# Performance work log

Measured on AMD Instinct MI355X. Metric: run time of the kernel, lower is better.

## Reference

```python
"""Hybrid autoregressive decoder trunk: interleaved RG-LRU (Hawk/Griffin) and mLSTM (xLSTM) layers.

Each layer: macaron half-step SwiGLU FFN -> [token mixer head groups || 4-head cross-attention into memory]
from ONE combined input projection, concatenated, ONE output projection -> macaron half-step SwiGLU FFN.
Layer l uses mixer (l mod 2): 0 = RG-LRU, 1 = mLSTM. Final RMSNorm.

Inputs: x (BATCH, SEQ, D_MODEL) float32, mem (BATCH, MEM_LEN, D_MODEL) float32, per-layer parameters.
Output: (BATCH, SEQ, D_MODEL).
"""
import jax, jax.numpy as jnp
from jax import lax

D_MODEL = 1024
BATCH = 8
SEQ = 2048
DEPTH = 4

MEM_LEN = 256
N_MIXERS = 2
MIX_WIDTH = 3 * D_MODEL // 2
XA_HEADS = 4
XA_HEAD_DIM = D_MODEL // 8
XA_WIDTH = XA_HEADS * XA_HEAD_DIM
IN_WIDTH = 2 * MIX_WIDTH + XA_WIDTH
OUT_WIDTH = MIX_WIDTH + XA_WIDTH
CONV_WIDTH = 4
LRU_BLOCKS = 8
LRU_BS = MIX_WIDTH // LRU_BLOCKS
LRU_C = 8.0
ML_HEADS = 4
ML_HEAD_DIM = MIX_WIDTH // ML_HEADS
ML_QKV_BS = 4
ML_QKV_BLOCKS = MIX_WIDTH // ML_QKV_BS
ML_CHUNK = 64
D_FF = ((8 * D_MODEL // 3 + 127) // 128) * 128
N_A = (DEPTH + 1) // 2
N_B = DEPTH // 2
EPS = 1e-6


F32 = jnp.float32


def _rmsnorm(x, g):
    xf = x.astype(F32)
    y = xf * lax.rsqrt(jnp.mean(xf * xf, axis=-1, keepdims=True) + EPS)
    return (y * g.astype(F32)).astype(x.dtype)


def _swiglu(x, w_gate, w_up, w_down):
    return (jax.nn.silu(x @ w_gate) * (x @ w_up)) @ w_down


def _causal_dwconv(x, w, b):
    k_w, s = w.shape[0], x.shape[1]
    xp = jnp.pad(x, ((0, 0), (k_w - 1, 0), (0, 0)))
    y = b + xp[:, 0:s] * w[0]
    for j in range(1, k_w):
        y = y + xp[:, j:j + s] * w[j]
    return y


def _block_diag(x, w):
    b, s, _ = x.shape
    n, bi, bo = w.shape
    y = jnp.einsum('bsni,nio->bsno', x.reshape(b, s, n, bi), w)
    return y.reshape(b, s, n * bo)


def _rg_lru(x, w_r, b_r, w_i, b_i, lam):
    xf = x.astype(F32)
    r = jax.nn.sigmoid((_block_diag(x, w_r) + b_r).astype(F32))
    gi = jax.nn.sigmoid((_block_diag(x, w_i) + b_i).astype(F32))
    log_a = -LRU_C * r * jax.nn.softplus(-lam.astype(F32))
    a = jnp.exp(log_a)
    u = jnp.sqrt(-jnp.expm1(2.0 * log_a)) * (gi * xf)

    def combine(e1, e2):
        a1, b1 = e1
        a2, b2 = e2
        return a1 * a2, a2 * b1 + b2

    _, h = lax.associative_scan(combine, (a, u), axis=1)
    return h.astype(x.dtype)


def _mlstm_chunkwise(q, k, v, log_i, log_f):
    b, s, h, dh = q.shape
    nc = s // ML_CHUNK

    def to_chunks(t):
        return jnp.moveaxis(t.reshape(b, nc, ML_CHUNK, h, dh), (1, 3), (0, 2))

    def gate_chunks(t):
        return t.reshape(b, nc, ML_CHUNK, h).transpose(1, 0, 3, 2)

    causal = jnp.tril(jnp.ones((ML_CHUNK, ML_CHUNK), dtype=bool))

    def step(carry, inp):
        c_s, n_s, m = carry
        qc, kc, vc, ic, fc = inp
        bcum = jnp.cumsum(fc, axis=-1)
        dmat = bcum[..., :, None] - bcum[..., None, :] + ic[..., None, :]
        dmat = jnp.where(causal, dmat, -jnp.inf)
        inter = bcum + m[..., None]
        m_t = jnp.maximum(inter, jnp.max(dmat, axis=-1))
        w_intra = jnp.exp(dmat - m_t[..., None])
        w_inter = jnp.exp(inter - m_t)
        sc = jnp.einsum('bhtd,bhsd->bhts', qc, kc) * w_intra
        num = jnp.einsum('bhts,bhsd->bhtd', sc, vc) + w_inter[..., None] * jnp.einsum('bhvk,bhtk->bhtv', c_s, qc)
        den = jnp.sum(sc, axis=-1) + w_inter * jnp.einsum('bhk,bhtk->bht', n_s, qc)
        h_out = num / jnp.maximum(jnp.abs(den), jnp.exp(-m_t))[..., None]
        b_last = bcum[..., -1]
        g = b_last[..., None] - bcum + ic
        m_new = jnp.maximum(b_last + m, jnp.max(g, axis=-1))
        w_s = jnp.exp(g - m_new[..., None])
        decay = jnp.exp(b_last + m - m_new)
        c_new = decay[..., None, None] * c_s + jnp.einsum('bhsv,bhsk->bhvk', vc * w_s[..., None], kc)
        n_new = decay[..., None] * n_s + jnp.einsum('bhs,bhsk->bhk', w_s, kc)
        return (c_new, n_new, m_new), h_out

    init = (jnp.zeros((b, h, dh, dh), F32), jnp.zeros((b, h, dh), F32), jnp.zeros((b, h), F32))
    _, hs = lax.scan(step, init, (to_chunks(q), to_chunks(k), to_chunks(v), gate_chunks(log_i), gate_chunks(log_f)))
    return hs.transpose(1, 0, 3, 2, 4).reshape(b, s, h, dh)


def _lru_mixer(main, gate, conv_w, conv_b, w_r, b_r, w_i, b_i, lam):
    xc = _causal_dwconv(main, conv_w, conv_b)
    return _rg_lru(xc, w_r, b_r, w_i, b_i, lam) * jax.nn.gelu(gate, approximate=True)


def _mlstm_mixer(main, gate, conv_w, conv_b, w_q, w_k, w_v, w_gates, b_gates, ln_g, skip):
    b, s, _ = main.shape
    xc = jax.nn.silu(_causal_dwconv(main, conv_w, conv_b))
    q = _block_diag(xc, w_q)
    k = _block_diag(xc, w_k)
    v = _block_diag(main, w_v)
    g = (jnp.concatenate([q, k, v], axis=-1) @ w_gates + b_gates).astype(F32)
    log_i = g[..., :ML_HEADS]
    log_f = jax.nn.log_sigmoid(g[..., ML_HEADS:])

    def heads(t):
        return t.astype(F32).reshape(b, s, ML_HEADS, ML_HEAD_DIM)

    h = _mlstm_chunkwise(heads(q), heads(k) * (ML_HEAD_DIM ** -0.5), heads(v), log_i, log_f)
    mu = jnp.mean(h, axis=-1, keepdims=True)
    var = jnp.mean(jnp.square(h - mu), axis=-1, keepdims=True)
    h = ((h - mu) * lax.rsqrt(var + EPS)).reshape(b, s, MIX_WIDTH) * ln_g.astype(F32)
    h = h.astype(main.dtype)
    return (h + skip * xc) * jax.nn.silu(gate)


def _cross_attn(qx, mem_n, w_mem_kv):
    b, s, _ = qx.shape
    k_m, v_m = jnp.split(mem_n @ w_mem_kv, 2, axis=-1)
    q = qx.reshape(b, s, XA_HEADS, XA_HEAD_DIM).astype(F32)
    k_m = k_m.reshape(b, -1, XA_HEADS, XA_HEAD_DIM).astype(F32)
    v_m = v_m.reshape(b, -1, XA_HEADS, XA_HEAD_DIM).astype(F32)
    sc = jnp.einsum('bshd,bmhd->bhsm', q, k_m) * (XA_HEAD_DIM ** -0.5)
    p = jax.nn.softmax(sc, axis=-1)
    o = jnp.einsum('bhsm,bmhd->bshd', p, v_m)
    return o.reshape(b, s, XA_WIDTH).astype(qx.dtype)


def setup_inputs(seed: int = 0) -> dict:
    key = jax.random.key(seed)
    it = iter(jax.random.split(key, 40))

    def normal(shape, fan_in):
        return jax.random.normal(next(it), shape, F32) * (fan_in ** -0.5)

    def gain(shape):
        return 1.0 + 0.02 * jax.random.normal(next(it), shape, F32)

    def bias(shape, scale=0.02):
        return scale * jax.random.normal(next(it), shape, F32)

    u = jax.random.uniform(next(it), (N_A, MIX_WIDTH), F32, minval=0.9, maxval=0.999)
    a0 = u ** (1.0 / LRU_C)
    lru_lambda = jnp.log(a0) - jnp.log1p(-a0)
    b_ig = bias((N_B, ML_HEADS), 0.1)
    b_fg = jnp.linspace(3.0, 6.0, ML_HEADS, dtype=F32)[None, :] + bias((N_B, ML_HEADS), 0.01)

    return {
        'x': normal((BATCH, SEQ, D_MODEL), 1),
        'mem': normal((BATCH, MEM_LEN, D_MODEL), 1),
        'ffn1_norm': gain((DEPTH, D_MODEL)),
        'ffn1_w_gate': normal((DEPTH, D_MODEL, D_FF), D_MODEL),
        'ffn1_w_up': normal((DEPTH, D_MODEL, D_FF), D_MODEL),
        'ffn1_w_down': normal((DEPTH, D_FF, D_MODEL), D_FF),
        'mix_norm': gain((DEPTH, D_MODEL)),
        'w_in': normal((DEPTH, D_MODEL, IN_WIDTH), D_MODEL),
        'mem_norm': gain((DEPTH, D_MODEL)),
        'w_mem_kv': normal((DEPTH, D_MODEL, 2 * XA_WIDTH), D_MODEL),
        'w_out': normal((DEPTH, OUT_WIDTH, D_MODEL), OUT_WIDTH),
        'ffn2_norm': gain((DEPTH, D_MODEL)),
        'ffn2_w_gate': normal((DEPTH, D_MODEL, D_FF), D_MODEL),
        'ffn2_w_up': normal((DEPTH, D_MODEL, D_FF), D_MODEL),
        'ffn2_w_down': normal((DEPTH, D_FF, D_MODEL), D_FF),
        'lru_conv_w': normal((N_A, CONV_WIDTH, MIX_WIDTH), CONV_WIDTH),
        'lru_conv_b': bias((N_A, MIX_WIDTH)),
        'lru_w_r': normal((N_A, LRU_BLOCKS, LRU_BS, LRU_BS), LRU_BS),
        'lru_b_r': bias((N_A, MIX_WIDTH)),
        'lru_w_i': normal((N_A, LRU_BLOCKS, LRU_BS, LRU_BS), LRU_BS),
        'lru_b_i': bias((N_A, MIX_WIDTH)),
        'lru_lambda': lru_lambda,
        'ml_conv_w': normal((N_B, CONV_WIDTH, MIX_WIDTH), CONV_WIDTH),
        'ml_conv_b': bias((N_B, MIX_WIDTH)),
        'ml_w_q': normal((N_B, ML_QKV_BLOCKS, ML_QKV_BS, ML_QKV_BS), ML_QKV_BS),
        'ml_w_k': normal((N_B, ML_QKV_BLOCKS, ML_QKV_BS, ML_QKV_BS), ML_QKV_BS),
        'ml_w_v': normal((N_B, ML_QKV_BLOCKS, ML_QKV_BS, ML_QKV_BS), ML_QKV_BS),
        'ml_w_gates': normal((N_B, 3 * MIX_WIDTH, 2 * ML_HEADS), 3 * MIX_WIDTH),
        'ml_b_gates': jnp.concatenate([b_ig, b_fg], axis=-1),
        'ml_ln_g': gain((N_B, MIX_WIDTH)),
        'ml_skip': gain((N_B, MIX_WIDTH)),
        'final_norm': gain((D_MODEL,)),
    }


def reference(x, mem, ffn1_norm, ffn1_w_gate, ffn1_w_up, ffn1_w_down, mix_norm, w_in, mem_norm, w_mem_kv, w_out,
              ffn2_norm, ffn2_w_gate, ffn2_w_up, ffn2_w_down, lru_conv_w, lru_conv_b, lru_w_r, lru_b_r, lru_w_i,
              lru_b_i, lru_lambda, ml_conv_w, ml_conv_b, ml_w_q, ml_w_k, ml_w_v, ml_w_gates, ml_b_gates, ml_ln_g,
              ml_skip, final_norm):
    h = x
    for l in range(DEPTH):
        h = h + 0.5 * _swiglu(_rmsnorm(h, ffn1_norm[l]), ffn1_w_gate[l], ffn1_w_up[l], ffn1_w_down[l])
        u = _rmsnorm(h, mix_norm[l]) @ w_in[l]
        main = u[..., :MIX_WIDTH]
        gate = u[..., MIX_WIDTH:2 * MIX_WIDTH]
        qx = u[..., 2 * MIX_WIDTH:]
        j = l // N_MIXERS
        if l % N_MIXERS == 0:
            y = _lru_mixer(main, gate, lru_conv_w[j], lru_conv_b[j], lru_w_r[j], lru_b_r[j], lru_w_i[j],
                           lru_b_i[j], lru_lambda[j])
        else:
            y = _mlstm_mixer(main, gate, ml_conv_w[j], ml_conv_b[j], ml_w_q[j], ml_w_k[j], ml_w_v[j],
                             ml_w_gates[j], ml_b_gates[j], ml_ln_g[j], ml_skip[j])
        xa = _cross_attn(qx, _rmsnorm(mem, mem_norm[l]), w_mem_kv[l])
        h = h + jnp.concatenate([y, xa], axis=-1) @ w_out[l]
        h = h + 0.5 * _swiglu(_rmsnorm(h, ffn2_norm[l]), ffn2_w_gate[l], ffn2_w_up[l], ffn2_w_down[l])
    return _rmsnorm(h, final_norm)
```

## Files before the change

### kernel.hip

```cpp
#include <hip/hip_runtime.h>
#include <hip/hip_cooperative_groups.h>
#include <cstdio>
namespace cg = cooperative_groups;

#define PROBE_ML2_REP 1
#define LAS __attribute__((address_space(3)))
typedef unsigned short bf16_t;
typedef short bf16x8 __attribute__((ext_vector_type(8)));
typedef short s16x4 __attribute__((ext_vector_type(4)));
typedef float f32x4 __attribute__((ext_vector_type(4)));
typedef unsigned u32x4 __attribute__((ext_vector_type(4)));
typedef unsigned u32x2 __attribute__((ext_vector_type(2)));
typedef LAS unsigned char* lds_t;

constexpr int T_ = 16384, D_ = 1024, SEQ_ = 2048, NB_ = 8, FF_ = 2816, MIXW = 1536, INW = 3584, OUTW = 2048, MEMT = 2048;
constexpr float EPS_ = 1e-6f;
constexpr int NTHR = 512;
constexpr int LDS_BYTES = 152 * 1024;

constexpr size_t SZ_GU = (size_t)5632 * 1024 * 2, SZ_DN = (size_t)1024 * 2816 * 2, SZ_IN = (size_t)3584 * 1024 * 2, SZ_KV = (size_t)1024 * 1024 * 2, SZ_OUT = (size_t)1024 * 2048 * 2;
constexpr size_t WL_GU1 = 0, WL_D1 = WL_GU1 + SZ_GU, WL_IN = WL_D1 + SZ_DN, WL_KV = WL_IN + SZ_IN, WL_OUT = WL_KV + SZ_KV, WL_GU2 = WL_OUT + SZ_OUT, WL_D2 = WL_GU2 + SZ_GU, WL_LAYER = WL_D2 + SZ_DN;
constexpr size_t WS_WB = 0;
constexpr size_t WS_U = WS_WB + 4 * WL_LAYER;
constexpr size_t WS_XC = WS_U + (size_t)T_ * INW * 2;
// ... 439 lines not shown
        if (tid < 384) { float A = 1.f, Hh = 0.f;
#pragma unroll
            for (int i = 0; i < 16; ++i) { const int t = 16 * sg + i; const float a = lds_ld<float>(L, AAo + (t * 48 + ch) * 4), uu = lds_ld<float>(L, UUo + (t * 48 + ch) * 4); Hh = a * Hh + uu; A *= a; }
            lds_st<float>(L, SEGo + (sg * 48 + ch) * 4, A); lds_st<float>(L, SEGo + 1536 + (sg * 48 + ch) * 4, Hh); }
        __syncthreads();
        if (tid < 384) { float h = lds_ld<float>(L, CARo + ((ck & 1) * 48 + ch) * 4);
            for (int s2 = 0; s2 < sg; ++s2) h = lds_ld<float>(L, SEGo + (s2 * 48 + ch) * 4) * h + lds_ld<float>(L, SEGo + 1536 + (s2 * 48 + ch) * 4);
#pragma unroll
            for (int i = 0; i < 16; ++i) { const int t = 16 * sg + i; const float a = lds_ld<float>(L, AAo + (t * 48 + ch) * 4), uu = lds_ld<float>(L, UUo + (t * 48 + ch) * 4); h = a * h + uu; lds_st<float>(L, UUo + (t * 48 + ch) * 4, h); }
            if (sg == 7) lds_st<float>(L, CARo + (((ck + 1) & 1) * 48 + ch) * 4, h); }
        __syncthreads();
#pragma unroll
        for (int k = 0; k < 2; ++k) { const int e = tid + NTHR * k;
            if (e < 128 * 6) { const int t = e / 6, c8 = e % 6;
                const f32x4 h0 = lds_ld<f32x4>(L, UUo + (t * 48 + 8 * c8) * 4), h1 = lds_ld<f32x4>(L, UUo + (t * 48 + 8 * c8 + 4) * 4);
                bf16_t* gp = U + (size_t)(b * SEQ_ + t0 + t) * INW + MIXW + n * 192 + 48 * q4 + 8 * c8; const u32x4 g = gpre[k];
                u32x4 w; w.x = cvt_pk_bf16(h0[0] * gelu_tanh_(bflo(g.x)), h0[1] * gelu_tanh_(bfhi(g.x))); w.y = cvt_pk_bf16(h0[2] * gelu_tanh_(bflo(g.y)), h0[3] * gelu_tanh_(bfhi(g.y)));
                w.z = cvt_pk_bf16(h1[0] * gelu_tanh_(bflo(g.z)), h1[1] * gelu_tanh_(bfhi(g.z))); w.w = cvt_pk_bf16(h1[2] * gelu_tanh_(bflo(g.w)), h1[3] * gelu_tanh_(bfhi(g.w)));
                st16_sc1(gp, w); } }
    }
}

__device__ __forceinline__ void xattn_item(CP& p, int item, lds_t L) {
    constexpr int KMo = 0, VMo = 69632;
    int tid_ = threadIdx.x; asm volatile("" : "+v"(tid_)); const int tid = tid_, lane = tid & 63, wid = tid >> 6, fr = lane & 15, fq = lane >> 4;
    const int slotx_ = item >> 3, pairx_ = (item & 7) * 4 + (slotx_ >> 4), b = pairx_ >> 2, hx = pairx_ & 3, qt = slotx_ & 15;
    bf16_t* U = (bf16_t*)(p.ws + WS_U); const bf16_t* KV = (const bf16_t*)(p.ws + WS_KVM);
    __syncthreads();
    for (int e = tid; e < 4096; e += NTHR) { const int key = e >> 4, ch = e & 15; const bf16_t* src = KV + (size_t)(b * 256 + key) * 1024 + hx * 128 + ch * 8;
        lds_st<u32x4>(L, KMo + key * 272 + ch * 16, *(const u32x4*)src); lds_st<u32x4>(L, VMo + key * 288 + ch * 16, *(const u32x4*)(src + 512)); }
    bf16_t* qrow = U + (size_t)(b * SEQ_ + qt * 128 + 16 * wid + fr) * INW + 2 * MIXW + hx * 128;
    bf16x8 Bq[4];
#pragma unroll
    for (int ks = 0; ks < 4; ++ks) Bq[ks] = *(const bf16x8*)(qrow + 32 * ks + 8 * fq);
    __syncthreads();
    f32x4 S[16];
#pragma unroll
    for (int kt = 0; kt < 16; ++kt) { f32x4 a = (f32x4){0.f, 0.f, 0.f, 0.f};
#pragma unroll
        for (int ks = 0; ks < 4; ++ks) a = MFMA16(lds_ld<bf16x8>(L, KMo + (16 * kt + fr) * 272 + (32 * ks + 8 * fq) * 2), Bq[ks], a);
        S[kt] = a; }
    float mx = -3.0e38f;
#pragma unroll
    for (int kt = 0; kt < 16; ++kt)
#pragma unroll
        for (int j = 0; j < 4; ++j) mx = fmaxf(mx, S[kt][j]);
    mx = fmaxf(mx, __shfl_xor(mx, 16)); mx = fmaxf(mx, __shfl_xor(mx, 32));
    const float sc = 0.08838834764831845f; float lsum = 0.f;
#pragma unroll
    for (int kt = 0; kt < 16; ++kt)
#pragma unroll
        for (int j = 0; j < 4; ++j) { const float e = __expf((S[kt][j] - mx) * sc); S[kt][j] = e; lsum += e; }
    lsum += __shfl_xor(lsum, 16); lsum += __shfl_xor(lsum, 32);
    f32x4 O[8];
#pragma unroll
    for (int dt = 0; dt < 8; ++dt) O[dt] = (f32x4){0.f, 0.f, 0.f, 0.f};
#pragma unroll
    for (int i = 0; i < 8; ++i) { const bf16x8 bp = pack8(S[2 * i], S[2 * i + 1]);
#pragma unroll
        for (int dt = 0; dt < 8; ++dt) { const int o0 = VMo + (32 * i + 4 * fq + (fr >> 2)) * 288 + (16 * dt + 4 * (fr & 3)) * 2;
#ifdef DBG_NOTR
            u32x4 af;
            { unsigned e[8];
#pragma unroll
              for (int j = 0; j < 8; ++j) { const int key = 32 * i + (j < 4 ? 4 * fq + j : 16 + 4 * fq + (j - 4)); e[j] = lds_ld<bf16_t>(L, VMo + key * 288 + (16 * dt + fr) * 2); }
              af.x = e[0] | (e[1] << 16); af.y = e[2] | (e[3] << 16); af.z = e[4] | (e[5] << 16); af.w = e[6] | (e[7] << 16); }
            (void)o0; O[dt] = MFMA16(__builtin_bit_cast(bf16x8, af), bp, O[dt]); } }
#else
            O[dt] = MFMA16(tr_pair(L, o0, o0 + 16 * 288), bp, O[dt]); } }
#endif
    float inv = frcp_(lsum);
#ifdef DBG_IDENT
    { const u32x4 q0 = __builtin_bit_cast(u32x4, Bq[0]);
#pragma unroll
      for (int dt = 0; dt < 8; ++dt) { O[dt][0] = bflo(q0.x) + dt; O[dt][1] = bfhi(q0.x); O[dt][2] = bflo(q0.y); O[dt][3] = bfhi(q0.y); } inv = 1.0f; }
#endif
#pragma unroll
    for (int dt = 0; dt < 8; ++dt) { u32x2 w; w.x = cvt_pk_bf16(O[dt][0] * inv, O[dt][1] * inv); w.y = cvt_pk_bf16(O[dt][2] * inv, O[dt][3] * inv);
        *(u32x2*)(qrow + 16 * dt + 4 * fq) = w; }
}

__device__ __forceinline__ void ml1_item(CP& p, int jl, int item, lds_t L) {
    int tid_ = threadIdx.x; asm volatile("" : "+v"(tid_)); const int tid = tid_, lane = tid & 63, wid = tid >> 6;
    const bf16_t* U = (const bf16_t*)(p.ws + WS_U); bf16_t* XC = (bf16_t*)(p.ws + WS_XC); float* G = (float*)(p.ws + WS_G);
    const int j = tid < 384 ? tid : 0;
    float cw[4][4], cb[4], Wx[4][8], Wm[4][8];
    {
#pragma unroll
        for (int k = 0; k < 4; ++k)
#pragma unroll
            for (int c = 0; c < 4; ++c) cw[k][c] = p.in[22][(size_t)jl * 4 * MIXW + (size_t)k * MIXW + 4 * j + c];
#pragma unroll
        for (int c = 0; c < 4; ++c) cb[c] = p.in[23][jl * MIXW + 4 * j + c];
        const float* wq = p.in[24] + ((size_t)jl * 384 + j) * 16; const float* wk = p.in[25] + ((size_t)jl * 384 + j) * 16; const float* wv = p.in[26] + ((size_t)jl * 384 + j) * 16;
        const float* Wg = p.in[27] + (size_t)jl * 4608 * 8;
#pragma unroll
        for (int i = 0; i < 4; ++i)
#pragma unroll
            for (int g = 0; g < 8; ++g) { Wx[i][g] = 0.f; Wm[i][g] = 0.f; }
#pragma unroll 1
        for (int o = 0; o < 4; ++o) {
            float gq[8], gk[8], gv[8];
#pragma unroll
            for (int g = 0; g < 8; ++g) { gq[g] = Wg[(size_t)(4 * j + o) * 8 + g]; gk[g] = Wg[(size_t)(MIXW + 4 * j + o) * 8 + g]; gv[g] = Wg[(size_t)(2 * MIXW + 4 * j + o) * 8 + g]; }
#pragma unroll
            for (int i = 0; i < 4; ++i) { const float a = wq[i * 4 + o], bk = wk[i * 4 + o], cv = wv[i * 4 + o];
#pragma unroll
                for (int g = 0; g < 8; ++g) { Wx[i][g] += a * gq[g] + bk * gk[g]; Wm[i][g] += cv * gv[g]; } } }
    }
    const int r0 = item * 64, tm0 = r0 % SEQ_;
    float x3[4], x2[4], x1[4], x0[4];
    auto ldx = [&](int row, float* x) { const u32x2 raw = *(const u32x2*)(U + (size_t)row * INW + 4 * j); x[0] = bflo(raw.x); x[1] = bfhi(raw.x); x[2] = bflo(raw.y); x[3] = bfhi(raw.y); };
#pragma unroll
    for (int c = 0; c < 4; ++c) { x3[c] = 0.f; x2[c] = 0.f; x1[c] = 0.f; }
    if (tm0 > 0) { ldx(r0 - 3, x3); ldx(r0 - 2, x2); ldx(r0 - 1, x1); }
    for (int tb = 0; tb < 8; ++tb) {
        __syncthreads();
        if (tid < 384) {
            u32x2 xraw[8];
#pragma unroll
            for (int tt = 0; tt < 8; ++tt) xraw[tt] = *(const u32x2*)(U + (size_t)(r0 + tb * 8 + tt) * INW + 4 * j);
#pragma unroll
            for (int tt = 0; tt < 8; ++tt) { const int row = r0 + tb * 8 + tt; x0[0] = bflo(xraw[tt].x); x0[1] = bfhi(xraw[tt].x); x0[2] = bflo(xraw[tt].y); x0[3] = bfhi(xraw[tt].y); float xc[4];
#pragma unroll
                for (int c = 0; c < 4; ++c) xc[c] = siluf_(cb[c] + cw[0][c] * x3[c] + cw[1][c] * x2[c] + cw[2][c] * x1[c] + cw[3][c] * x0[c]);
                u32x2 w; w.x = cvt_pk_bf16(xc[0], xc[1]); w.y = cvt_pk_bf16(xc[2], xc[3]); *(u32x2*)(XC + (size_t)row * MIXW + 4 * j) = w;
#pragma unroll
                for (int g = 0; g < 8; ++g) { float s = 0.f;
#pragma unroll
                    for (int i = 0; i < 4; ++i) s += xc[i] * Wx[i][g] + x0[i] * Wm[i][g];
                    lds_st<float>(L, ((tt * 8 + g) * 388 + tid) * 4, s); }
#pragma unroll
                for (int c = 0; c < 4; ++c) { x3[c] = x2[c]; x2[c] = x1[c]; x1[c] = x0[c]; } }
        }
        __syncthreads();
        {
            const int row = tid >> 3, part = tid & 7; float s = 0.f;
#pragma unroll
            for (int i = 0; i < 12; ++i) { const f32x4 v = lds_ld<f32x4>(L, (row * 388 + part * 48 + 4 * i) * 4); s += (v[0] + v[1]) + (v[2] + v[3]); }
            s += __shfl_xor(s, 1); s += __shfl_xor(s, 2); s += __shfl_xor(s, 4);
            if (part == 0) { const int g = row & 7; const float v = s + p.in[28][jl * 8 + g]; G[(size_t)(r0 + tb * 8 + (row >> 3)) * 8 + g] = g < 4 ? v : -softplusf_(-v); }
        }
    }
}

__device__ __forceinline__ void ml2_item(CP& p, int jl, int item, lds_t L) {
    constexpr int QIo = 0, KIo = 50176, VIo = 100352, PTo = 109568, WQKo = 118784, WVo = 131072, SCo = 132096, NSo = 134144, OXo = 0;
    constexpr int IBo = SCo, MTo = SCo + 256, WIo = SCo + 512, EMo = SCo + 768, WSo = SCo + 1024, DNo = SCo + 1280, NQo = SCo + 1536, MIo = SCo + 1792;
    int tid_ = threadIdx.x; asm volatile("" : "+v"(tid_)); const int tid = tid_, lane = tid & 63, wid = tid >> 6, fr = lane & 15, fq = lane >> 4;
    const int slot_ = item >> 3, pair_ = (item & 7) * 4 + slot_ / 6, b = pair_ >> 2, hh = pair_ & 3, vb = slot_ % 6;
    const int vt = wid & 3, kh = wid >> 2;
    const bf16_t* U = (const bf16_t*)(p.ws + WS_U); const bf16_t* XC = (const bf16_t*)(p.ws + WS_XC); const float* G = (const float*)(p.ws + WS_G); bf16_t* HO = (bf16_t*)(p.ws + WS_HOUT);
    __syncthreads();
    for (int idx = tid; idx < 3072; idx += NTHR) { const int jb = idx >> 5, e = idx & 31; const size_t bo = ((size_t)jl * 384 + hh * 96 + jb) * 16;
        lds_st<float>(L, WQKo + idx * 4, e < 16 ? p.in[24][bo + e] : p.in[25][bo + e - 16]); }
    if (tid < 256) lds_st<float>(L, WVo + tid * 4, p.in[26][((size_t)jl * 384 + hh * 96 + vb * 16 + (tid >> 4)) * 16 + (tid & 15)]);
    if (tid < 384) lds_st<float>(L, NSo + tid * 4, 0.f);
    f32x4 CT[12];
#pragma unroll
    for (int i = 0; i < 12; ++i) CT[i] = (f32x4){0.f, 0.f, 0.f, 0.f};
    float m_cur = 0.f;
    const int cg = tid % 48, rg = (tid / 48) & 7;
    u32x4 pre[4]; float pli = 0.f, plf = 0.f;
    if (tid < 384) {
#pragma unroll
        for (int it = 0; it < 4; ++it) pre[it] = *(const u32x4*)(XC + (size_t)(b * SEQ_ + rg * 8 + it) * MIXW + hh * 384 + 8 * cg);
    }
    if (wid == 0) { pli = G[(size_t)(b * SEQ_ + lane) * 8 + hh]; plf = G[(size_t)(b * SEQ_ + lane) * 8 + 4 + hh]; }
    for (int c = 0; c < 32; ++c) {
        const int r0 = b * SEQ_ + 64 * c;
        __syncthreads();
        if (wid == 0) {
            const float li = pli, lf = plf;
            float bc = lf;
#pragma unroll
            for (int d = 1; d < 64; d <<= 1) { const float v = __shfl_up(bc, d); if (lane >= d) bc += v; }
            const float ib = li - bc; float pm = ib;
#pragma unroll
            for (int d = 1; d < 64; d <<= 1) { const float v = __shfl_up(pm, d); if (lane >= d) pm = fmaxf(pm, v); }
            const float Mt = fmaxf(m_cur, pm), M63 = __shfl(Mt, 63), bl = __shfl(bc, 63);
            lds_st<float>(L, IBo + lane * 4, ib); lds_st<float>(L, MTo + lane * 4, Mt); lds_st<float>(L, WIo + lane * 4, __expf(m_cur - Mt)); lds_st<float>(L, EMo + lane * 4, __expf(-(bc + Mt)));
            lds_st<float>(L, WSo + lane * 4, __expf(ib - M63)); lds_st<float>(L, DNo + lane * 4, 0.f);
            if (lane == 0) { lds_st<float>(L, MIo, __expf(m_cur - M63)); lds_st<float>(L, MIo + 4, bl + M63); }
        }
        if (tid < 384) {
            u32x4 late[4];
#pragma unroll
            for (int it = 0; it < 4; ++it) late[it] = *(const u32x4*)(XC + (size_t)(r0 + rg * 8 + 4 + it) * MIXW + hh * 384 + 8 * cg);
#pragma unroll
            for (int bk = 0; bk < 2; ++bk) {
                f32x4 wqv[4], wkv[4];
#pragma unroll
                for (int i = 0; i < 4; ++i) { wqv[i] = lds_ld<f32x4>(L, WQKo + (2 * cg + bk) * 128 + i * 16); wkv[i] = lds_ld<f32x4>(L, WQKo + (2 * cg + bk) * 128 + 64 + i * 16); }
#pragma unroll
                for (int it = 0; it < 8; ++it) { const int t = rg * 8 + it; const u32x4 raw = it < 4 ? pre[it] : late[it - 4];
                    const unsigned w0 = bk ? raw.z : raw.x, w1 = bk ? raw.w : raw.y;
                    const float x0 = bflo(w0), x1 = bfhi(w0), x2 = bflo(w1), x3 = bfhi(w1);
                    const f32x4 aq = wqv[0] * x0 + wqv[1] * x1 + wqv[2] * x2 + wqv[3] * x3;
                    const f32x4 ak = (wkv[0] * x0 + wkv[1] * x1 + wkv[2] * x2 + wkv[3] * x3) * 0.05103103630798288f;
                    u32x2 qw, kw; qw.x = cvt_pk_bf16(aq[0], aq[1]); qw.y = cvt_pk_bf16(aq[2], aq[3]); kw.x = cvt_pk_bf16(ak[0], ak[1]); kw.y = cvt_pk_bf16(ak[2], ak[3]);
                    lds_st<u32x2>(L, QIo + t * 784 + cg * 16 + bk * 8, qw); lds_st<u32x2>(L, KIo + t * 784 + cg * 16 + bk * 8, kw);
                    if ((it & 1) == 1) __builtin_amdgcn_sched_barrier(0); }
            }
        } else {
#pragma unroll 4
            for (int it = 0; it < 8; ++it) { const int e = (tid - 384) + 128 * it, t = e >> 4, jb = e & 15;
                const u32x2 raw = *(const u32x2*)(U + (size_t)(r0 + t) * INW + hh * 384 + vb * 64 + 4 * jb);
                const float x[4] = {bflo(raw.x), bfhi(raw.x), bflo(raw.y), bfhi(raw.y)};
                f32x4 av = lds_ld<f32x4>(L, WVo + jb * 64) * x[0];
#pragma unroll
                for (int i = 1; i < 4; ++i) av = av + lds_ld<f32x4>(L, WVo + jb * 64 + i * 16) * x[i];
                u32x2 w; w.x = cvt_pk_bf16(av[0], av[1]); w.y = cvt_pk_bf16(av[2], av[3]); lds_st<u32x2>(L, VIo + t * 144 + jb * 8, w); }
        }
        __syncthreads();
        const float decay = lds_ld<float>(L, MIo), m_new = lds_ld<float>(L, MIo + 4);
        {
            const int tt = wid & 3, hf = wid >> 2;
            f32x4 s0 = (f32x4){0.f, 0.f, 0.f, 0.f}, s1 = s0;
            const bool do0 = (2 * hf) <= tt, do1 = (2 * hf + 1) <= tt;
            if (do0) {
#pragma unroll
                for (int ks = 0; ks < 12; ++ks) { const bf16x8 bq = lds_ld<bf16x8>(L, QIo + (16 * tt + fr) * 784 + (32 * ks + 8 * fq) * 2);
                    s0 = MFMA16(lds_ld<bf16x8>(L, KIo + (32 * hf + fr) * 784 + (32 * ks + 8 * fq) * 2), bq, s0);
                    if (do1) s1 = MFMA16(lds_ld<bf16x8>(L, KIo + (32 * hf + 16 + fr) * 784 + (32 * ks + 8 * fq) * 2), bq, s1);
                    if ((ks & 3) == 3) __builtin_amdgcn_sched_barrier(0); } }
            const int t = 16 * tt + fr; const float Mt = lds_ld<float>(L, MTo + t * 4); float psum = 0.f;
#pragma unroll
            for (int sti = 0; sti < 2; ++sti) { const int sb = 32 * hf + 16 * sti + 4 * fq; const f32x4 ibv = lds_ld<f32x4>(L, IBo + sb * 4); f32x4 sv = sti ? s1 : s0; float pv[4];
#pragma unroll
                for (int rg = 0; rg < 4; ++rg) { const int s = sb + rg; pv[rg] = (s <= t) ? sv[rg] * __expf(ibv[rg] - Mt) : 0.f; psum += pv[rg]; }
                u32x2 w; w.x = cvt_pk_bf16(pv[0], pv[1]); w.y = cvt_pk_bf16(pv[2], pv[3]); lds_st<u32x2>(L, PTo + t * 144 + sb * 2, w); }
            psum += __shfl_xor(psum, 16); psum += __shfl_xor(psum, 32);
            if (fq == 0) __hip_atomic_fetch_add((LAS float*)(L + DNo + t * 4), psum, __ATOMIC_RELAXED, __HIP_MEMORY_SCOPE_WORKGROUP);
        }
        f32x4 ao[4];
#pragma unroll
        for (int i = 0; i < 4; ++i) ao[i] = (f32x4){0.f, 0.f, 0.f, 0.f};
#pragma unroll
        for (int i = 0; i < 6; ++i) { const bf16x8 af = pack8(CT[2 * i], CT[2 * i + 1]);
#pragma unroll
            for (int t2 = 0; t2 < 4; ++t2) { const int qo = QIo + (16 * t2 + fr) * 784 + (192 * kh + 32 * i + 4 * fq) * 2;
                const s16x4 lo = lds_ld<s16x4>(L, qo), hi = lds_ld<s16x4>(L, qo + 32);
                ao[t2] = MFMA16(af, __builtin_shufflevector(lo, hi, 0, 1, 2, 3, 4, 5, 6, 7), ao[t2]); }
            __builtin_amdgcn_sched_barrier(0); }
#pragma unroll
        for (int t2 = 0; t2 < 4; ++t2) { const float wi = lds_ld<float>(L, WIo + (16 * t2 + fr) * 4); ao[t2] = ao[t2] * wi; }
        {
            const int t = tid >> 3, part = tid & 7; float s = 0.f;
#pragma unroll
            for (int i = 0; i < 6; ++i) { const u32x4 raw = lds_ld<u32x4>(L, QIo + t * 784 + part * 96 + i * 16);
                const f32x4 n0 = lds_ld<f32x4>(L, NSo + (part * 48 + i * 8) * 4), n1 = lds_ld<f32x4>(L, NSo + (part * 48 + i * 8 + 4) * 4);
                s += bflo(raw.x) * n0[0] + bfhi(raw.x) * n0[1] + bflo(raw.y) * n0[2] + bfhi(raw.y) * n0[3] + bflo(raw.z) * n1[0] + bfhi(raw.z) * n1[1] + bflo(raw.w) * n1[2] + bfhi(raw.w) * n1[3]; }
            s += __shfl_xor(s, 1); s += __shfl_xor(s, 2); s += __shfl_xor(s, 4);
            if (part == 0) lds_st<float>(L, NQo + t * 4, s);
        }
        __syncthreads();
        if (c + 1 < 32) {
            if (tid < 384) {
#pragma unroll
                for (int it = 0; it < 4; ++it) pre[it] = *(const u32x4*)(XC + (size_t)(r0 + 64 + rg * 8 + it) * MIXW + hh * 384 + 8 * cg);
            }
            if (wid == 0) { pli = G[(size_t)(r0 + 64 + lane) * 8 + hh]; plf = G[(size_t)(r0 + 64 + lane) * 8 + 4 + hh]; }
        }
        {
            const int o0 = VIo + (32 * kh + 8 * fq + (fr >> 2)) * 144 + (16 * vt + 4 * (fr & 3)) * 2;
            const bf16x8 av = tr_pair(L, o0, o0 + 4 * 144);
#pragma unroll
            for (int t2 = 0; t2 < 4; ++t2) ao[t2] = MFMA16(av, lds_ld<bf16x8>(L, PTo + (16 * t2 + fr) * 144 + (32 * kh + 8 * fq) * 2), ao[t2]);
        }
        if (kh == 1) {
#pragma unroll
            for (int t2 = 0; t2 < 4; ++t2)
#pragma unroll
                for (int rg = 0; rg < 4; ++rg) lds_st<float>(L, OXo + ((vt * 16 + 4 * fq + rg) * 64 + 16 * t2 + fr) * 4, ao[t2][rg]);
        }
        {
            bf16x8 bv[2];
#pragma unroll
            for (int ks = 0; ks < 2; ++ks) { const int o0 = VIo + (32 * ks + 8 * fq + (fr >> 2)) * 144 + (16 * vt + 4 * (fr & 3)) * 2;
                const bf16x8 raw = tr_pair(L, o0, o0 + 4 * 144); const u32x4 rw = __builtin_bit_cast(u32x4, raw);
                const f32x4 w0 = lds_ld<f32x4>(L, WSo + (32 * ks + 8 * fq) * 4), w1 = lds_ld<f32x4>(L, WSo + (32 * ks + 8 * fq + 4) * 4);
                u32x4 o; o.x = cvt_pk_bf16(bflo(rw.x) * w0[0], bfhi(rw.x) * w0[1]); o.y = cvt_pk_bf16(bflo(rw.y) * w0[2], bfhi(rw.y) * w0[3]);
                o.z = cvt_pk_bf16(bflo(rw.z) * w1[0], bfhi(rw.z) * w1[1]); o.w = cvt_pk_bf16(bflo(rw.w) * w1[2], bfhi(rw.w) * w1[3]);
                bv[ks] = __builtin_bit_cast(bf16x8, o); }
#pragma unroll
            for (int kt = 0; kt < 12; ++kt) { f32x4 a = CT[kt] * decay;
#pragma unroll
                for (int ks = 0; ks < 2; ++ks) { const int o0 = KIo + (32 * ks + 8 * fq + (fr >> 2)) * 784 + (192 * kh + 16 * kt + 4 * (fr & 3)) * 2;
                    a = MFMA16(tr_pair(L, o0, o0 + 4 * 784), bv[ks], a); }
                CT[kt] = a; if ((kt & 1) == 1) __builtin_amdgcn_sched_barrier(0); }
        }
        if (tid < 192) { float n0 = decay * lds_ld<float>(L, NSo + tid * 8), n1 = decay * lds_ld<float>(L, NSo + tid * 8 + 4);
#pragma unroll 4
            for (int s4 = 0; s4 < 16; ++s4) { const f32x4 w4 = lds_ld<f32x4>(L, WSo + s4 * 16);
#pragma unroll
                for (int j = 0; j < 4; ++j) { const unsigned kk = lds_ld<unsigned>(L, KIo + (4 * s4 + j) * 784 + tid * 4); n0 += w4[j] * bflo(kk); n1 += w4[j] * bfhi(kk); } }
            lds_st<float>(L, NSo + tid * 8, n0); lds_st<float>(L, NSo + tid * 8 + 4, n1); }
        __syncthreads();
        if (kh == 0) {
#pragma unroll
            for (int t2 = 0; t2 < 4; ++t2) { const int t = 16 * t2 + fr;
                const float dn = fmaxf(fabsf(lds_ld<float>(L, DNo + t * 4) + lds_ld<float>(L, WIo + t * 4) * lds_ld<float>(L, NQo + t * 4)), lds_ld<float>(L, EMo + t * 4));
                const float inv = frcp_(dn); float hv[4];
#pragma unroll
                for (int rg = 0; rg < 4; ++rg) hv[rg] = (ao[t2][rg] + lds_ld<float>(L, OXo + ((vt * 16 + 4 * fq + rg) * 64 + t) * 4)) * inv;
                u32x2 w; w.x = cvt_pk_bf16(hv[0], hv[1]); w.y = cvt_pk_bf16(hv[2], hv[3]);
                *(u32x2*)(HO + (size_t)(r0 + t) * MIXW + hh * 384 + vb * 64 + 16 * vt + 4 * fq) = w; }
        }
        m_cur = m_new;
    }
}

__device__ __forceinline__ void phase_ml3(CP& p, int jl) {
    int tid_ = threadIdx.x; asm volatile("" : "+v"(tid_)); const int tid = tid_, lane = tid & 63, wid = tid >> 6;
    bf16_t* U = (bf16_t*)(p.ws + WS_U); const bf16_t* XC = (const bf16_t*)(p.ws + WS_XC); const bf16_t* HO = (const bf16_t*)(p.ws + WS_HOUT);
    const int gw = blockIdx.x * 8 + wid, nw = gridDim.x * 8, hh = gw & 3;
    float lg[6], sk[6];
#pragma unroll
    for (int i = 0; i < 3; ++i) { const int c = jl * MIXW + hh * 384 + 128 * i + 2 * lane; lg[2 * i] = p.in[29][c]; lg[2 * i + 1] = p.in[29][c + 1]; sk[2 * i] = p.in[30][c]; sk[2 * i + 1] = p.in[30][c + 1]; }
    for (int rb = (gw >> 2) * 4; rb < T_; rb += (nw >> 2) * 4) {
        unsigned hr[4][3], xr[4][3], gr[4][3];
#pragma unroll
        for (int r = 0; r < 4; ++r)
#pragma unroll
            for (int i = 0; i < 3; ++i) { const int c = hh * 384 + 128 * i + 2 * lane; const size_t row = (size_t)(rb + r);
                hr[r][i] = *(const unsigned*)(HO + row * MIXW + c); xr[r][i] = *(const unsigned*)(XC + row * MIXW + c); gr[r][i] = *(const unsigned*)(U + row * INW + MIXW + c); }
#pragma unroll
        for (int r = 0; r < 4; ++r) { float h[6]; float s = 0.f;
#pragma unroll
            for (int i = 0; i < 3; ++i) { h[2 * i] = bflo(hr[r][i]); h[2 * i + 1] = bfhi(hr[r][i]); s += h[2 * i] + h[2 * i + 1]; }
            const float mu = wave_sum(s) * (1.0f / 384.0f); float v2 = 0.f;
#pragma unroll
            for (int i = 0; i < 6; ++i) { h[i] -= mu; v2 += h[i] * h[i]; }
            const float rstd = rsqrtf(wave_sum(v2) * (1.0f / 384.0f) + EPS_);
#pragma unroll
            for (int i = 0; i < 3; ++i) { const int c = hh * 384 + 128 * i + 2 * lane;
                const float y0 = (h[2 * i] * rstd * lg[2 * i] + sk[2 * i] * bflo(xr[r][i])) * siluf_(bflo(gr[r][i]));
                const float y1 = (h[2 * i + 1] * rstd * lg[2 * i + 1] + sk[2 * i + 1] * bfhi(xr[r][i])) * siluf_(bfhi(gr[r][i]));
                *(unsigned*)(U + (size_t)(rb + r) * INW + MIXW + c) = cvt_pk_bf16(y0, y1); } }
    }
}

__device__ __forceinline__ void phase_final(CP& p) {
    int tid_ = threadIdx.x; asm volatile("" : "+v"(tid_)); const int tid = tid_, lane = tid & 63, wid = tid >> 6; float* out = p.out; const float* g = p.in[31]; const bf16_t* HB = (const bf16_t*)(p.ws + WS_HB);
    for (int row = blockIdx.x * 8 + wid; row < T_; row += gridDim.x * 8) { float v[16]; float s2 = 0.f;
#pragma unroll
        for (int i = 0; i < 2; ++i) { const u32x4 hw = *(const u32x4*)(HB + (size_t)row * D_ + i * 512 + lane * 8);
            v[8 * i + 0] = bflo(hw.x); v[8 * i + 1] = bfhi(hw.x); v[8 * i + 2] = bflo(hw.y); v[8 * i + 3] = bfhi(hw.y); v[8 * i + 4] = bflo(hw.z); v[8 * i + 5] = bfhi(hw.z); v[8 * i + 6] = bflo(hw.w); v[8 * i + 7] = bfhi(hw.w); }
#pragma unroll
        for (int i = 0; i < 16; ++i) s2 += v[i] * v[i];
        const float rs = rsqrtf(wave_sum(s2) * (1.0f / 1024.0f) + EPS_);
#pragma unroll
        for (int i = 0; i < 2; ++i) { const int c = i * 512 + lane * 8; const f32x4 g0 = *(const f32x4*)(g + c), g1 = *(const f32x4*)(g + c + 4);
            *(f32x4*)(out + (size_t)row * D_ + c) = (f32x4){v[8 * i] * rs * g0[0], v[8 * i + 1] * rs * g0[1], v[8 * i + 2] * rs * g0[2], v[8 * i + 3] * rs * g0[3]};
            *(f32x4*)(out + (size_t)row * D_ + c + 4) = (f32x4){v[8 * i + 4] * rs * g1[0], v[8 * i + 5] * rs * g1[1], v[8 * i + 6] * rs * g1[2], v[8 * i + 7] * rs * g1[3]}; } }
}

constexpr int MK_PRO = 1, MK_GEMM = 2, MK_LRU = 4, MK_XA = 8, MK_ML1 = 16, MK_ML2 = 32, MK_ML3 = 64, MK_FIN = 128, MK_ALL = 255;
template <int MASK>
__global__ void __launch_bounds__(NTHR, 2) mega(P p_arg) {
    extern __shared__ __attribute__((aligned(16))) unsigned char shm[];
    lds_t L = (lds_t)shm;
    cg::grid_group grid = cg::this_grid();
    CP* kp0 = (CP*)__builtin_amdgcn_kernarg_segment_ptr();
    const int G = (int)gridDim.x, bid = (int)blockIdx.x;
    const int ph_lo = p_arg.ph_lo, ph_hi = p_arg.ph_hi, coop = p_arg.coop, sub = p_arg.pad;
    __builtin_amdgcn_fence(__ATOMIC_ACQUIRE, "agent");
    if (threadIdx.x < 4) *(volatile LAS unsigned*)(L + LDS_BYTES - 16 + 4 * threadIdx.x) = 0u;
    __syncthreads();
    XcdBarrier xbar = xcd_barrier_post((unsigned*)(p_arg.ws + WS_BAR), (volatile LAS unsigned*)(L + LDS_BYTES - 16));
    for (int ph = ph_lo; ph < ph_hi; ++ph) {
        CP* kp = kp0; asm volatile("" : "+s"(kp)); CP& p = *kp; unsigned char* ws = p.ws;
        int type, l = 0;
        if (ph == 0) type = 0; else if (ph == 33) type = 11;
        else { const int q = ph - 1, pr = q >> 4, r = q & 15;
            if (r < 7) { l = 2 * pr; type = r < 3 ? r + 1 : (r == 3 ? 4 : r + 4); }
            else { l = 2 * pr + 1; const int r2 = r - 7; type = r2 < 3 ? r2 + 1 : r2 + 2; } }
        const unsigned char* wb = ws + WS_WB + (size_t)l * WL_LAYER; const int jl = l >> 1;
        float* SS = (float*)(ws + WS_SS); bf16_t* HB = (bf16_t*)(ws + WS_HB); bf16_t* U = (bf16_t*)(ws + WS_U);
#ifdef PROBE_REP_TYPES
        const int nrep = ((PROBE_REP_TYPES >> type) & 1) ? 2 : 1;
#else
        const int nrep = 1;
#endif
        for (int rep = 0; rep < nrep; ++rep) {
        if (type == 0) { if constexpr ((MASK & MK_PRO) != 0) phase_prologue(p, L); }
        else {
        const bool split = (l == 3) && coop && G == 256;
        const int tbase = (l + 1) * 5888;
        const bool gemm_now = (type == 1 || type == 9 || type == 2 || type == 8 || type == 10 || type == 3) || (type == 6 && split && bid >= 192);
        if (gemm_now) {
            if constexpr ((MASK & MK_GEMM) != 0) {
            const int npass = ((type == 3 && !split) || (type == 1 && split)) ? 2 : 1;
            for (int pass = 0; pass < npass; ++pass) {
                pg8::Gemm g; pg8::EpiAll E; int c = bid, Ge = G, sf = 1 << 30, sl = 0;
                g.M = T_; g.N = 1024; g.K = 1024; g.lda = 1024; g.A = HB; E.O = U; E.ldc = INW; E.H = p.out; E.ssn = SS; E.ss = SS;
                const bool kvpass = (type == 3 && !split && pass == 0) || (type == 1 && split && pass == 1);
                if (kvpass) { E.mode = 1; g.A = (const bf16_t*)(ws + WS_MEMB); g.Bt = (const bf16_t*)(wb + WL_KV); g.M = MEMT; E.O = (bf16_t*)(ws + WS_KVM); E.ldc = 1024; E.ss = (const float*)(ws + WS_SSM);
                    if (type == 1) c = bid >= 128 ? bid - 128 : (1 << 20); }
                else if (type == 1 || type == 9) { g.Bt = (const bf16_t*)(wb + (type == 1 ? WL_GU1 : WL_GU2)); g.N = 5632; E.mode = 0; }
                else if (type == 3) { E.mode = 1; g.Bt = (const bf16_t*)(wb + WL_IN);
                    if (split) { g.N = 2048; sf = 6; sl = 6; }
                    else { g.N = INW; c = (bid + (G / 16) * 8) % G; } }
                else if (type == 6) { E.mode = 1; g.Bt = (const bf16_t*)(wb + WL_IN); g.N = 1536; sf = 0; sl = 6; Ge = 64; c = bid - 192; }
                else { E.mode = 2; E.O = HB; E.ssn = SS;
                    if (type == 8) { g.A = U + MIXW; g.Bt = (const bf16_t*)(wb + WL_OUT); g.K = OUTW; g.lda = INW; }
                    else { g.A = U; g.Bt = (const bf16_t*)(wb + (type == 2 ? WL_D1 : WL_D2)); g.K = FF_; g.lda = FF_; } }
                pg8::StaticOrder S; S.init(g.M, g.N, Ge, c); S.sf = sf; S.sl = sl; pg8::gemm_phase(L, g, S, E);
            }
            if constexpr ((MASK & MK_PRO) != 0) {
                if (l < 3 && G == 256) {
                    if (type == 1 && bid >= 128) transpose_range(p, L, tbase + (bid - 128), tbase + 2200, 128);
                    else if (type == 3 && bid >= 32 && bid < 128) transpose_range(p, L, tbase + 2200 + (bid - 32), tbase + 3688, 96);
                    else if (type == 9 && bid >= 128) transpose_range(p, L, tbase + 3688 + (bid - 128), tbase + 5888, 128);
                } else if (l < 3 && type == 9) transpose_range(p, L, tbase + bid, tbase + 5888, G);
            } }
        }
        if (type == 4) {

            if constexpr ((MASK & MK_LRU) != 0) { if (sub != 2) for (int it = bid; it < 256; it += G) lru_item(p, jl, it, L); }
            if constexpr ((MASK & MK_XA) != 0) { if (sub != 1) { for (int it = bid; it < 512; it += G) xattn_item(p, it, L);
// ... 90 lines not shown
```

Measured before the change: 4.524 ms.

## Precompute mLSTM q/k projections in ml1 and recompute conv output in ml3

The ml1 pass now applies the block-diagonal q and k projections directly to the conv output and writes bf16 Q into the XC buffer and K into the output buffer, which serves as scratch. The chunkwise ml2 kernel then loads precomputed Q/K straight into LDS instead of recomputing them per value block, and it prefetches V inputs as 16-byte loads. ml3 recomputes the causal conv+SiLU from U rather than reading the stored conv output. This removes redundant q/k projection math repeated across the six value-block items per head. The cost is an extra K write and read stream, plus the output buffer doubling as scratch.

```diff
diff --git a/kernel.hip b/kernel.hip
--- a/kernel.hip
+++ b/kernel.hip
@@ -545,9 +545,13 @@
 
 __device__ __forceinline__ void ml1_item(CP& p, int jl, int item, lds_t L) {
     int tid_ = threadIdx.x; asm volatile("" : "+v"(tid_)); const int tid = tid_, lane = tid & 63, wid = tid >> 6;
-    const bf16_t* U = (const bf16_t*)(p.ws + WS_U); bf16_t* XC = (bf16_t*)(p.ws + WS_XC); float* G = (float*)(p.ws + WS_G);
+    const bf16_t* U = (const bf16_t*)(p.ws + WS_U); bf16_t* QB = (bf16_t*)(p.ws + WS_XC); bf16_t* KB = (bf16_t*)p.out; float* G = (float*)(p.ws + WS_G);
     const int j = tid < 384 ? tid : 0;
     float cw[4][4], cb[4], Wx[4][8], Wm[4][8];
+    f32x4 wq4[4], wk4[4];
+    { const float* wqp = p.in[24] + ((size_t)jl * 384 + j) * 16; const float* wkp = p.in[25] + ((size_t)jl * 384 + j) * 16;
+#pragma unroll
+      for (int i = 0; i < 4; ++i) { wq4[i] = *(const f32x4*)(wqp + 4 * i); wk4[i] = *(const f32x4*)(wkp + 4 * i); } }
     {
 #pragma unroll
         for (int k = 0; k < 4; ++k)
@@ -587,7 +591,10 @@
             for (int tt = 0; tt < 8; ++tt) { const int row = r0 + tb * 8 + tt; x0[0] = bflo(xraw[tt].x); x0[1] = bfhi(xraw[tt].x); x0[2] = bflo(xraw[tt].y); x0[3] = bfhi(xraw[tt].y); float xc[4];
 #pragma unroll
                 for (int c = 0; c < 4; ++c) xc[c] = siluf_(cb[c] + cw[0][c] * x3[c] + cw[1][c] * x2[c] + cw[2][c] * x1[c] + cw[3][c] * x0[c]);
-                u32x2 w; w.x = cvt_pk_bf16(xc[0], xc[1]); w.y = cvt_pk_bf16(xc[2], xc[3]); *(u32x2*)(XC + (size_t)row * MIXW + 4 * j) = w;
+                { const f32x4 q = wq4[0] * xc[0] + wq4[1] * xc[1] + wq4[2] * xc[2] + wq4[3] * xc[3];
+                  const f32x4 k = (wk4[0] * xc[0] + wk4[1] * xc[1] + wk4[2] * xc[2] + wk4[3] * xc[3]) * 0.05103103630798288f;
+                  u32x2 w; w.x = cvt_pk_bf16(q[0], q[1]); w.y = cvt_pk_bf16(q[2], q[3]); *(u32x2*)(QB + (size_t)row * MIXW + 4 * j) = w;
+                  w.x = cvt_pk_bf16(k[0], k[1]); w.y = cvt_pk_bf16(k[2], k[3]); *(u32x2*)(KB + (size_t)row * MIXW + 4 * j) = w; }
 #pragma unroll
                 for (int g = 0; g < 8; ++g) { float s = 0.f;
 #pragma unroll
@@ -613,10 +620,8 @@
     int tid_ = threadIdx.x; asm volatile("" : "+v"(tid_)); const int tid = tid_, lane = tid & 63, wid = tid >> 6, fr = lane & 15, fq = lane >> 4;
     const int slot_ = item >> 3, pair_ = (item & 7) * 4 + slot_ / 6, b = pair_ >> 2, hh = pair_ & 3, vb = slot_ % 6;
     const int vt = wid & 3, kh = wid >> 2;
-    const bf16_t* U = (const bf16_t*)(p.ws + WS_U); const bf16_t* XC = (const bf16_t*)(p.ws + WS_XC); const float* G = (const float*)(p.ws + WS_G); bf16_t* HO = (bf16_t*)(p.ws + WS_HOUT);
+    const bf16_t* U = (const bf16_t*)(p.ws + WS_U); const bf16_t* QB = (const bf16_t*)(p.ws + WS_XC); const bf16_t* KB = (const bf16_t*)p.out; const float* G = (const float*)(p.ws + WS_G); bf16_t* HO = (bf16_t*)(p.ws + WS_HOUT);
     __syncthreads();
-    for (int idx = tid; idx < 3072; idx += NTHR) { const int jb = idx >> 5, e = idx & 31; const size_t bo = ((size_t)jl * 384 + hh * 96 + jb) * 16;
-        lds_st<float>(L, WQKo + idx * 4, e < 16 ? p.in[24][bo + e] : p.in[25][bo + e - 16]); }
     if (tid < 256) lds_st<float>(L, WVo + tid * 4, p.in[26][((size_t)jl * 384 + hh * 96 + vb * 16 + (tid >> 4)) * 16 + (tid & 15)]);
     if (tid < 384) lds_st<float>(L, NSo + tid * 4, 0.f);
     f32x4 CT[12];
@@ -624,10 +629,13 @@
     for (int i = 0; i < 12; ++i) CT[i] = (f32x4){0.f, 0.f, 0.f, 0.f};
     float m_cur = 0.f;
     const int cg = tid % 48, rg = (tid / 48) & 7;
-    u32x4 pre[4]; float pli = 0.f, plf = 0.f;
+    u32x4 pre[8]; float pli = 0.f, plf = 0.f;
     if (tid < 384) {
 #pragma unroll
-        for (int it = 0; it < 4; ++it) pre[it] = *(const u32x4*)(XC + (size_t)(b * SEQ_ + rg * 8 + it) * MIXW + hh * 384 + 8 * cg);
+        for (int it = 0; it < 4; ++it) { pre[it] = *(const u32x4*)(QB + (size_t)(b * SEQ_ + rg * 8 + it) * MIXW + hh * 384 + 8 * cg); pre[4 + it] = *(const u32x4*)(KB + (size_t)(b * SEQ_ + rg * 8 + it) * MIXW + hh * 384 + 8 * cg); }
+    } else {
+#pragma unroll
+        for (int it = 0; it < 4; ++it) { const int e = (tid - 384) + 128 * it; pre[it] = *(const u32x4*)(U + (size_t)(b * SEQ_ + (e >> 3)) * INW + hh * 384 + vb * 64 + 8 * (e & 7)); }
     }
     if (wid == 0) { pli = G[(size_t)(b * SEQ_ + lane) * 8 + hh]; plf = G[(size_t)(b * SEQ_ + lane) * 8 + 4 + hh]; }
     for (int c = 0; c < 32; ++c) {
@@ -647,33 +655,20 @@
             if (lane == 0) { lds_st<float>(L, MIo, __expf(m_cur - M63)); lds_st<float>(L, MIo + 4, bl + M63); }
         }
         if (tid < 384) {
-            u32x4 late[4];
-#pragma unroll
-            for (int it = 0; it < 4; ++it) late[it] = *(const u32x4*)(XC + (size_t)(r0 + rg * 8 + 4 + it) * MIXW + hh * 384 + 8 * cg);
-#pragma unroll
-            for (int bk = 0; bk < 2; ++bk) {
-                f32x4 wqv[4], wkv[4];
-#pragma unroll
-                for (int i = 0; i < 4; ++i) { wqv[i] = lds_ld<f32x4>(L, WQKo + (2 * cg + bk) * 128 + i * 16); wkv[i] = lds_ld<f32x4>(L, WQKo + (2 * cg + bk) * 128 + 64 + i * 16); }
-#pragma unroll
-                for (int it = 0; it < 8; ++it) { const int t = rg * 8 + it; const u32x4 raw = it < 4 ? pre[it] : late[it - 4];
-                    const unsigned w0 = bk ? raw.z : raw.x, w1 = bk ? raw.w : raw.y;
-                    const float x0 = bflo(w0), x1 = bfhi(w0), x2 = bflo(w1), x3 = bfhi(w1);
-                    const f32x4 aq = wqv[0] * x0 + wqv[1] * x1 + wqv[2] * x2 + wqv[3] * x3;
-                    const f32x4 ak = (wkv[0] * x0 + wkv[1] * x1 + wkv[2] * x2 + wkv[3] * x3) * 0.05103103630798288f;
-                    u32x2 qw, kw; qw.x = cvt_pk_bf16(aq[0], aq[1]); qw.y = cvt_pk_bf16(aq[2], aq[3]); kw.x = cvt_pk_bf16(ak[0], ak[1]); kw.y = cvt_pk_bf16(ak[2], ak[3]);
-                    lds_st<u32x2>(L, QIo + t * 784 + cg * 16 + bk * 8, qw); lds_st<u32x2>(L, KIo + t * 784 + cg * 16 + bk * 8, kw);
-                    if ((it & 1) == 1) __builtin_amdgcn_sched_barrier(0); }
-            }
+            u32x4 lq[4], lk[4];
+#pragma unroll
+            for (int it = 0; it < 4; ++it) { lq[it] = *(const u32x4*)(QB + (size_t)(r0 + rg * 8 + 4 + it) * MIXW + hh * 384 + 8 * cg); lk[it] = *(const u32x4*)(KB + (size_t)(r0 + rg * 8 + 4 + it) * MIXW + hh * 384 + 8 * cg); }
+#pragma unroll
+            for (int it = 0; it < 8; ++it) { const int t = rg * 8 + it;
+                lds_st<u32x4>(L, QIo + t * 784 + cg * 16, it < 4 ? pre[it] : lq[it - 4]); lds_st<u32x4>(L, KIo + t * 784 + cg * 16, it < 4 ? pre[4 + it] : lk[it - 4]); }
         } else {
-#pragma unroll 4
-            for (int it = 0; it < 8; ++it) { const int e = (tid - 384) + 128 * it, t = e >> 4, jb = e & 15;
-                const u32x2 raw = *(const u32x2*)(U + (size_t)(r0 + t) * INW + hh * 384 + vb * 64 + 4 * jb);
-                const float x[4] = {bflo(raw.x), bfhi(raw.x), bflo(raw.y), bfhi(raw.y)};
-                f32x4 av = lds_ld<f32x4>(L, WVo + jb * 64) * x[0];
-#pragma unroll
-                for (int i = 1; i < 4; ++i) av = av + lds_ld<f32x4>(L, WVo + jb * 64 + i * 16) * x[i];
-                u32x2 w; w.x = cvt_pk_bf16(av[0], av[1]); w.y = cvt_pk_bf16(av[2], av[3]); lds_st<u32x2>(L, VIo + t * 144 + jb * 8, w); }
+#pragma unroll
+            for (int it = 0; it < 4; ++it) { const int e = (tid - 384) + 128 * it, t = e >> 3, cp = e & 7; const u32x4 raw = pre[it];
+                const float x[8] = {bflo(raw.x), bfhi(raw.x), bflo(raw.y), bfhi(raw.y), bflo(raw.z), bfhi(raw.z), bflo(raw.w), bfhi(raw.w)};
+                f32x4 av0 = lds_ld<f32x4>(L, WVo + (2 * cp) * 64) * x[0], av1 = lds_ld<f32x4>(L, WVo + (2 * cp + 1) * 64) * x[4];
+#pragma unroll
+                for (int i = 1; i < 4; ++i) { av0 = av0 + lds_ld<f32x4>(L, WVo + (2 * cp) * 64 + i * 16) * x[i]; av1 = av1 + lds_ld<f32x4>(L, WVo + (2 * cp + 1) * 64 + i * 16) * x[4 + i]; }
+                lds_st<bf16x8>(L, VIo + t * 144 + cp * 16, pack8(av0, av1)); }
         }
         __syncthreads();
         const float decay = lds_ld<float>(L, MIo), m_new = lds_ld<float>(L, MIo + 4);
@@ -721,7 +716,10 @@
         if (c + 1 < 32) {
             if (tid < 384) {
 #pragma unroll
-                for (int it = 0; it < 4; ++it) pre[it] = *(const u32x4*)(XC + (size_t)(r0 + 64 + rg * 8 + it) * MIXW + hh * 384 + 8 * cg);
+                for (int it = 0; it < 4; ++it) { pre[it] = *(const u32x4*)(QB + (size_t)(r0 + 64 + rg * 8 + it) * MIXW + hh * 384 + 8 * cg); pre[4 + it] = *(const u32x4*)(KB + (size_t)(r0 + 64 + rg * 8 + it) * MIXW + hh * 384 + 8 * cg); }
+            } else {
+#pragma unroll
+                for (int it = 0; it < 4; ++it) { const int e = (tid - 384) + 128 * it; pre[it] = *(const u32x4*)(U + (size_t)(r0 + 64 + (e >> 3)) * INW + hh * 384 + vb * 64 + 8 * (e & 7)); }
             }
             if (wid == 0) { pli = G[(size_t)(r0 + 64 + lane) * 8 + hh]; plf = G[(size_t)(r0 + 64 + lane) * 8 + 4 + hh]; }
         }
@@ -776,18 +774,27 @@
 
 __device__ __forceinline__ void phase_ml3(CP& p, int jl) {
     int tid_ = threadIdx.x; asm volatile("" : "+v"(tid_)); const int tid = tid_, lane = tid & 63, wid = tid >> 6;
-    bf16_t* U = (bf16_t*)(p.ws + WS_U); const bf16_t* XC = (const bf16_t*)(p.ws + WS_XC); const bf16_t* HO = (const bf16_t*)(p.ws + WS_HOUT);
+    bf16_t* U = (bf16_t*)(p.ws + WS_U); const bf16_t* HO = (const bf16_t*)(p.ws + WS_HOUT);
     const int gw = blockIdx.x * 8 + wid, nw = gridDim.x * 8, hh = gw & 3;
-    float lg[6], sk[6];
-#pragma unroll
-    for (int i = 0; i < 3; ++i) { const int c = jl * MIXW + hh * 384 + 128 * i + 2 * lane; lg[2 * i] = p.in[29][c]; lg[2 * i + 1] = p.in[29][c + 1]; sk[2 * i] = p.in[30][c]; sk[2 * i + 1] = p.in[30][c + 1]; }
+    float lg[6], sk[6], cw[4][6], cb[6];
+#pragma unroll
+    for (int i = 0; i < 3; ++i) { const int c = jl * MIXW + hh * 384 + 128 * i + 2 * lane; lg[2 * i] = p.in[29][c]; lg[2 * i + 1] = p.in[29][c + 1]; sk[2 * i] = p.in[30][c]; sk[2 * i + 1] = p.in[30][c + 1];
+        cb[2 * i] = p.in[23][c]; cb[2 * i + 1] = p.in[23][c + 1];
+#pragma unroll
+        for (int k = 0; k < 4; ++k) { cw[k][2 * i] = p.in[22][(size_t)jl * 4 * MIXW + (size_t)k * MIXW + hh * 384 + 128 * i + 2 * lane]; cw[k][2 * i + 1] = p.in[22][(size_t)jl * 4 * MIXW + (size_t)k * MIXW + hh * 384 + 128 * i + 2 * lane + 1]; } }
     for (int rb = (gw >> 2) * 4; rb < T_; rb += (nw >> 2) * 4) {
-        unsigned hr[4][3], xr[4][3], gr[4][3];
+        unsigned hr[4][3], gr[4][3], mr[7][3];
+        const int tm = rb % SEQ_;
 #pragma unroll
         for (int r = 0; r < 4; ++r)
 #pragma unroll
             for (int i = 0; i < 3; ++i) { const int c = hh * 384 + 128 * i + 2 * lane; const size_t row = (size_t)(rb + r);
-                hr[r][i] = *(const unsigned*)(HO + row * MIXW + c); xr[r][i] = *(const unsigned*)(XC + row * MIXW + c); gr[r][i] = *(const unsigned*)(U + row * INW + MIXW + c); }
+                hr[r][i] = *(const unsigned*)(HO + row * MIXW + c); gr[r][i] = *(const unsigned*)(U + row * INW + MIXW + c); }
+#pragma unroll
+        for (int q = 0; q < 7; ++q)
+#pragma unroll
+            for (int i = 0; i < 3; ++i) { const int c = hh * 384 + 128 * i + 2 * lane;
+                mr[q][i] = (tm + q - 3 >= 0) ? *(const unsigned*)(U + (size_t)(rb + q - 3) * INW + c) : 0u; }
 #pragma unroll
         for (int r = 0; r < 4; ++r) { float h[6]; float s = 0.f;
 #pragma unroll
@@ -798,8 +805,12 @@
             const float rstd = rsqrtf(wave_sum(v2) * (1.0f / 384.0f) + EPS_);
 #pragma unroll
             for (int i = 0; i < 3; ++i) { const int c = hh * 384 + 128 * i + 2 * lane;
-                const float y0 = (h[2 * i] * rstd * lg[2 * i] + sk[2 * i] * bflo(xr[r][i])) * siluf_(bflo(gr[r][i]));
-                const float y1 = (h[2 * i + 1] * rstd * lg[2 * i + 1] + sk[2 * i + 1] * bfhi(xr[r][i])) * siluf_(bfhi(gr[r][i]));
+                float x0 = cb[2 * i], x1 = cb[2 * i + 1];
+#pragma unroll
+                for (int k = 0; k < 4; ++k) { x0 += cw[k][2 * i] * bflo(mr[r + k][i]); x1 += cw[k][2 * i + 1] * bfhi(mr[r + k][i]); }
+                x0 = siluf_(x0); x1 = siluf_(x1);
+                const float y0 = (h[2 * i] * rstd * lg[2 * i] + sk[2 * i] * x0) * siluf_(bflo(gr[r][i]));
+                const float y1 = (h[2 * i + 1] * rstd * lg[2 * i + 1] + sk[2 * i + 1] * x1) * siluf_(bfhi(gr[r][i]));
                 *(unsigned*)(U + (size_t)(rb + r) * INW + MIXW + c) = cvt_pk_bf16(y0, y1); } }
     }
 }
```

Result: faster. 4.357 ms (-3.7%).
